# Kernel tuning notes

Measured on AMD Instinct MI355X. Metric: run time of the kernel, lower is better.

The kernel has to match this reference:

```python
"""One inference step (DEPTH layers) of a hybrid decoder trunk with Hymba-style parallel head groups.

Each layer: RMSNorm -> ONE combined input projection whose columns are split between
  group A: HGRN2 gated linear recurrence with state expansion (8 heads, key dim 128, value dim 128)
  group B: Conformer convolution module (GLU -> causal depthwise conv width 31 -> per-token
           group norm over channel groups -> swish)
-> concat over groups -> ONE output projection (which also acts as the Conformer's final
pointwise projection) -> residual; RMSNorm -> SwiGLU FFN -> residual. One final RMSNorm.
16 learned meta tokens are prepended to prompt sequences and dropped from y_prompt.

Inputs:
  x_prompt   (BATCH, SEQ, D_MODEL)
  x_sample   (DEC_BATCH, DEC_SEQ, D_MODEL)
  state_hgrn (DEPTH, DEC_BATCH, A_HEADS, A_DK, A_DV)   recurrent matrix state of group A
  state_conv (DEPTH, DEC_BATCH, CONV_W-1, B_WIDTH)     last 30 depthwise-conv input rows of group B
  + weights.
Outputs (tuple):
  y_prompt              (BATCH, SEQ, D_MODEL)
  y_sample              (DEC_BATCH, DEC_SEQ, D_MODEL)
  new_state_hgrn_prompt (DEPTH, BATCH, A_HEADS, A_DK, A_DV)
  new_state_conv_prompt (DEPTH, BATCH, CONV_W-1, B_WIDTH)
  new_state_hgrn_sample (DEPTH, DEC_BATCH, A_HEADS, A_DK, A_DV)
  new_state_conv_sample (DEPTH, DEC_BATCH, CONV_W-1, B_WIDTH)
"""
import jax, jax.numpy as jnp
from jax import lax

D_MODEL = 2048
BATCH = 4
SEQ = 2048
DEPTH = 1
DEC_BATCH = 128
DEC_SEQ = 1

N_META = 16
MIX_WIDTH = D_MODEL
A_WIDTH = MIX_WIDTH // 2
B_WIDTH = MIX_WIDTH - A_WIDTH
A_EXPAND = 128
A_HEADS = A_WIDTH // A_EXPAND
A_DK = A_EXPAND
A_DV = A_WIDTH // A_HEADS
CHUNK = 64
CONV_W = 31
B_GROUPS = 8
D_FF = -(-8 * D_MODEL // (3 * 256)) * 256
IN_COLS = 4 * A_WIDTH + 2 * B_WIDTH
EPS = 1e-6


def _rmsnorm(x, g):
    xf = x.astype(jnp.float32)
    y = xf * lax.rsqrt(jnp.mean(xf * xf, axis=-1, keepdims=True) + EPS)
    return (y * g.astype(jnp.float32)).astype(x.dtype)


def _gla_chunk(S0, q, k, v, logf):
    """Exact causal gated linear recurrence over one chunk.
    S_t = diag(f_t) S_{t-1} + k_t v_t^T,  o_t = S_t^T q_t.
    q,k,logf: (B,H,C,dk)  v: (B,H,C,dv)  S0: (B,H,dk,dv)"""
    C = q.shape[2]
    b = jnp.cumsum(logf, axis=2)
    mask = jnp.tril(jnp.ones((C, C), dtype=bool))[None, None, :, :, None]
    diff = b[:, :, :, None, :] - b[:, :, None, :, :]
    decay = jnp.exp(jnp.where(mask, diff, -jnp.inf))
    scores = jnp.einsum('bhtk,bhsk,bhtsk->bhts', q, k, decay)
    o = jnp.einsum('bhts,bhsv->bhtv', scores, v) + \
        jnp.einsum('bhtk,bhkv->bhtv', q * jnp.exp(b), S0)
    b_last = b[:, :, -1, :]
    S_new = jnp.exp(b_last)[..., None] * S0 + \
        jnp.einsum('bhsk,bhsv->bhkv', k * jnp.exp(b_last[:, :, None, :] - b), v)
    return o, S_new


def _hgrn_prompt(q, k, v, logf):
    """Prompt sequences: meta tokens form their own leading chunk, real tokens follow in CHUNK blocks."""
    B, H, T, _ = q.shape
    S0 = jnp.zeros((B, H, A_DK, A_DV), jnp.float32)
    o_meta, S = _gla_chunk(S0, q[:, :, :N_META], k[:, :, :N_META], v[:, :, :N_META], logf[:, :, :N_META])
    n_chunks = (T - N_META) // CHUNK

    def to_chunks(t):
        t = t[:, :, N_META:]
        return t.reshape(B, H, n_chunks, CHUNK, t.shape[-1]).transpose(2, 0, 1, 3, 4)

    def step(S_c, xs):
        qc, kc, vc, fc = xs
        o_c, S_n = _gla_chunk(S_c, qc, kc, vc, fc)
        return S_n, o_c

    S, o_rest = lax.scan(step, S, (to_chunks(q), to_chunks(k), to_chunks(v), to_chunks(logf)))
    o_rest = o_rest.transpose(1, 2, 0, 3, 4).reshape(B, H, n_chunks * CHUNK, A_DV)
    return jnp.concatenate([o_meta, o_rest], axis=2), S


def _layer(h, conv_buf, S0, is_prompt, lb, g_mix, w_in, hgrn_g, conv_w, conv_b, gn_g, gn_b,
           w_out, g_ffn, w_gate, w_up, w_down):
    B, T, _ = h.shape
    f32 = jnp.float32
    z = _rmsnorm(h, g_mix) @ w_in
    q, f, i, og, ga, gb = jnp.split(
        z, [A_WIDTH, 2 * A_WIDTH, 3 * A_WIDTH, 4 * A_WIDTH, 4 * A_WIDTH + B_WIDTH], axis=-1)

    def heads(t, d):
        return t.reshape(B, T, A_HEADS, d).transpose(0, 2, 1, 3).astype(f32)

    fgate = lb + (1.0 - lb) * jax.nn.sigmoid(f.astype(f32))
    qh = jax.nn.silu(heads(q, A_DK))
    kh = heads(1.0 - fgate, A_DK)
    logf = heads(jnp.log(fgate), A_DK)
    vh = heads(i, A_DV)
    if is_prompt:
        o, S_new = _hgrn_prompt(qh, kh, vh, logf)
    else:
        o, S_new = _gla_chunk(S0.astype(f32), qh, kh, vh, logf)
    o = o.transpose(0, 2, 1, 3)
    o = o * lax.rsqrt(jnp.mean(o * o, axis=-1, keepdims=True) + EPS) * hgrn_g.astype(f32).reshape(A_HEADS, A_DV)
    o_a = o.reshape(B, T, A_WIDTH) * jax.nn.silu(og.astype(f32))

    u = ga.astype(f32) * jax.nn.sigmoid(gb.astype(f32))
    ucat = jnp.concatenate([conv_buf.astype(f32), u], axis=1)
    c = lax.conv_general_dilated(ucat, conv_w.astype(f32)[:, None, :], window_strides=(1,),
                                 padding='VALID', dimension_numbers=('NWC', 'WIO', 'NWC'),
                                 feature_group_count=B_WIDTH) + conv_b.astype(f32)
    new_buf = ucat[:, -(CONV_W - 1):]
    cg = c.reshape(B, T, B_GROUPS, B_WIDTH // B_GROUPS)
    mu = jnp.mean(cg, axis=-1, keepdims=True)
    var = jnp.mean(jnp.square(cg - mu), axis=-1, keepdims=True)
    cn = ((cg - mu) * lax.rsqrt(var + EPS)).reshape(B, T, B_WIDTH) * gn_g.astype(f32) + gn_b.astype(f32)
    o_b = jax.nn.silu(cn)

    h = h + jnp.concatenate([o_a, o_b], axis=-1).astype(h.dtype) @ w_out

    hf = _rmsnorm(h, g_ffn)
    h = h + (jax.nn.silu(hf @ w_gate) * (hf @ w_up)) @ w_down
    return h, S_new, new_buf


def setup_inputs(seed: int = 0) -> dict:
    key = jax.random.key(seed)
    ks = jax.random.split(key, 20)
    n = jax.random.normal
    return {
        "x_prompt": n(ks[0], (BATCH, SEQ, D_MODEL), jnp.float32),
        "x_sample": n(ks[1], (DEC_BATCH, DEC_SEQ, D_MODEL), jnp.float32),
        "state_hgrn": 0.3 * n(ks[2], (DEPTH, DEC_BATCH, A_HEADS, A_DK, A_DV), jnp.float32),
        "state_conv": n(ks[3], (DEPTH, DEC_BATCH, CONV_W - 1, B_WIDTH), jnp.float32),
        "meta_tokens": n(ks[4], (N_META, D_MODEL), jnp.float32),
        "norm_mix_g": 1.0 + 0.02 * n(ks[5], (DEPTH, D_MODEL), jnp.float32),
        "w_in": n(ks[6], (DEPTH, D_MODEL, IN_COLS), jnp.float32) * D_MODEL ** -0.5,
        "lb_logits": 0.5 * n(ks[7], (DEPTH + 1, A_WIDTH), jnp.float32),
        "hgrn_norm_g": 1.0 + 0.02 * n(ks[8], (DEPTH, A_WIDTH), jnp.float32),
        "conv_w": n(ks[9], (DEPTH, CONV_W, B_WIDTH), jnp.float32) * CONV_W ** -0.5,
        "conv_b": 0.02 * n(ks[10], (DEPTH, B_WIDTH), jnp.float32),
        "gn_g": 1.0 + 0.02 * n(ks[11], (DEPTH, B_WIDTH), jnp.float32),
        "gn_b": 0.02 * n(ks[12], (DEPTH, B_WIDTH), jnp.float32),
        "w_out": n(ks[13], (DEPTH, MIX_WIDTH, D_MODEL), jnp.float32) * MIX_WIDTH ** -0.5,
        "norm_ffn_g": 1.0 + 0.02 * n(ks[14], (DEPTH, D_MODEL), jnp.float32),
        "w_ffn_gate": n(ks[15], (DEPTH, D_MODEL, D_FF), jnp.float32) * D_MODEL ** -0.5,
        "w_ffn_up": n(ks[16], (DEPTH, D_MODEL, D_FF), jnp.float32) * D_MODEL ** -0.5,
        "w_ffn_down": n(ks[17], (DEPTH, D_FF, D_MODEL), jnp.float32) * D_FF ** -0.5,
        "norm_final_g": 1.0 + 0.02 * n(ks[18], (D_MODEL,), jnp.float32),
    }


def reference(x_prompt, x_sample, state_hgrn, state_conv, meta_tokens, norm_mix_g, w_in, lb_logits,
              hgrn_norm_g, conv_w, conv_b, gn_g, gn_b, w_out, norm_ffn_g, w_ffn_gate, w_ffn_up,
              w_ffn_down, norm_final_g):
    lb_all = jnp.cumsum(jax.nn.softmax(lb_logits.astype(jnp.float32), axis=0), axis=0)

    hp = jnp.concatenate(
        [jnp.broadcast_to(meta_tokens.astype(x_prompt.dtype)[None], (x_prompt.shape[0], N_META, D_MODEL)), x_prompt],
        axis=1)
    hs = x_sample
    zero_buf = jnp.zeros((x_prompt.shape[0], CONV_W - 1, B_WIDTH), jnp.float32)

    sp_list, cp_list, ss_list, cs_list = [], [], [], []
    for l in range(DEPTH):
        p = (lb_all[l], norm_mix_g[l], w_in[l], hgrn_norm_g[l], conv_w[l], conv_b[l], gn_g[l], gn_b[l],
             w_out[l], norm_ffn_g[l], w_ffn_gate[l], w_ffn_up[l], w_ffn_down[l])
        hp, S_p, buf_p = _layer(hp, zero_buf, None, True, *p)
        hs, S_s, buf_s = _layer(hs, state_conv[l], state_hgrn[l], False, *p)
        sp_list.append(S_p.astype(x_prompt.dtype))
        cp_list.append(buf_p.astype(x_prompt.dtype))
        ss_list.append(S_s.astype(x_sample.dtype))
        cs_list.append(buf_s.astype(x_sample.dtype))

    y_prompt = _rmsnorm(hp, norm_final_g)[:, N_META:]
    y_sample = _rmsnorm(hs, norm_final_g)
    new_state_hgrn_prompt = jnp.stack(sp_list)
    new_state_conv_prompt = jnp.stack(cp_list)
    new_state_hgrn_sample = jnp.stack(ss_list)
    new_state_conv_sample = jnp.stack(cs_list)
    return (y_prompt, y_sample, new_state_hgrn_prompt, new_state_conv_prompt, new_state_hgrn_sample, new_state_conv_sample)
```

## Files before the change

kernel.hip:

```cpp
#include <hip/hip_runtime.h>
#include <hip/hip_cooperative_groups.h>
#include <cstdio>
#include <cstdint>
namespace cg = cooperative_groups;
namespace pg8 {
#define PG8_LAS __attribute__((address_space(3)))
typedef unsigned short bf16_t;
typedef short bf16x8 __attribute__((ext_vector_type(8)));
typedef float f32x4 __attribute__((ext_vector_type(4)));
typedef unsigned u32x4 __attribute__((ext_vector_type(4)));
constexpr int BM = 256, BK = 64, HALF = 128, HTB = HALF * BK * 2  , STAGE_BYTES = 8 * HTB, NXCD = 8, WGM = 8;

__host__ __device__ __forceinline__ int lds_byte(int r, int c) { const int st = (r >> 4) * 2 + (c >> 5), rr = r & 15, cc = c & 31, ob = rr * 64 + cc * 2; return st * 1024 + (ob ^ (((ob >> 9) & 1) << 5)); }
__host__ __device__ __forceinline__ void stage_rc(int b, int& R, int& C) { const int st = b / 1024, sb = b % 1024, swz = sb ^ (((sb >> 9) & 1) << 5); R = (st >> 1) * 16 + swz / 64; C = (st & 1) * 32 + (swz % 64) / 2; }
__host__ __device__ __forceinline__ int perm32(int rho) { const int n = rho >> 4, i = rho & 15; return 8 * (i >> 2) + 4 * n + (i & 3); }

struct Unit { int pm, pn, k0, nt; };
struct Gemm { const bf16_t* A; const bf16_t* Bt; int M, N, K; };

struct StaticOrder {
    int nM, nN, nwg, G, c, ntf;
    __host__ __device__ void init(int M, int N, int G_, int c_, int K_) { nM = M / BM; nN = N / BM; nwg = nM * nN; G = G_; c = c_; ntf = K_ / BK; }
    __host__ __device__ bool next(int i, Unit& u) const {
        const long L = (long)i * G + c; if (L >= nwg) return false;
// ... 407 lines not shown
    float* ctl = (float*)(ws + WS_CTL);
    for (int i = blockIdx.x * 512 + tid; i < AW; i += gridDim.x * 512) { const float l0 = a.in[I_LB][i], l1 = a.in[I_LB][AW + i]; const float mx = fmaxf(l0, l1);
        const float e0 = __expf(l0 - mx), e1 = __expf(l1 - mx); ctl[i] = e0 / (e0 + e1); }
    for (int i = blockIdx.x * 512 + tid; i < MP; i += gridDim.x * 512) { ctl[16384 + i] = 0.f; ctl[32768 + i] = 0.f; }
}

constexpr int L_KT2 = 2048, L_TOT = 0, L_QP = 2048, L_QT = 19456, L_KT = 36864, L_VT = 54272, L_ST = 72704, L_PM = 107520, L_OB = 19456;
constexpr int RS_K = 136, RS_S = 72;
__device__ __forceinline__ void chunk_rows(int it, int& rowbase, int& nvalid, int& col0) {
    const int c = it % NCHUNK, bh = it / NCHUNK, h = bh & 7, b = bh >> 3;
    col0 = h * 128;
    if (c == 0) { rowbase = b * TP; nvalid = NMETA; } else { rowbase = b * TP + NMETA + (c - 1) * 64; nvalid = 64; }
}
__device__ __forceinline__ bf16x8 lds_frag(const LAS unsigned char* p) { return *(const LAS bf16x8*)p; }

__device__ __forceinline__ void hgrn_local(const Args& a, LAS unsigned char* lds, int tid, int lane, int wave) {
    unsigned char* ws = a.ws;
    const float* LF = (const float*)(ws + WS_LF); const bf16* V = (const bf16*)(ws + WS_V);
    bf16* SB = (bf16*)(ws + WS_SB); float* AC = (float*)(ws + WS_AC);
    LAS float* tot = (LAS float*)(lds + L_TOT);
    const int c_ = tid & 127, seg = tid >> 7;
    for (int it = blockIdx.x; it < NITEM; it += gridDim.x) {
        int rowbase, nvalid, col0; chunk_rows(it, rowbase, nvalid, col0);
        float lf[16], pre[16];
#pragma unroll
        for (int i = 0; i < 16; ++i) { const int s = seg * 16 + i; lf[i] = s < nvalid ? LF[(size_t)(rowbase + s) * 1024 + col0 + c_] : 0.f; }
        float run = 0.f;
#pragma unroll
        for (int i = 0; i < 16; ++i) { run += lf[i]; pre[i] = run; }
        tot[seg * 128 + c_] = run;
        unsigned vv[8];
#pragma unroll
        for (int i = 0; i < 8; ++i) { const int s = seg * 16 + 2 * i;
            const unsigned lo = s < nvalid ? V[(size_t)(rowbase + s) * 1024 + col0 + c_] : 0u, hi = s + 1 < nvalid ? V[(size_t)(rowbase + s + 1) * 1024 + col0 + c_] : 0u;
            vv[i] = lo | (hi << 16); }
        __syncthreads();
        const float t0 = tot[c_], t1 = tot[128 + c_], t2 = tot[256 + c_], t3 = tot[384 + c_];
        const float off = seg == 0 ? 0.f : (seg == 1 ? t0 : (seg == 2 ? t0 + t1 : t0 + t1 + t2)), blast = (t0 + t1) + (t2 + t3);
        unsigned kk[8];
#pragma unroll
        for (int i = 0; i < 8; ++i) {
            const float k0 = (1.f - __expf(lf[2 * i])) * __expf(blast - (off + pre[2 * i])), k1 = (1.f - __expf(lf[2 * i + 1])) * __expf(blast - (off + pre[2 * i + 1]));
            kk[i] = pk2(k0, k1); }
        LAS unsigned char* kt = lds + L_KT2 + c_ * (RS_S * 2) + seg * 32;
        LAS unsigned char* vt = lds + L_VT + c_ * (RS_S * 2) + seg * 32;
        *(LAS v4u*)kt = (v4u){kk[0], kk[1], kk[2], kk[3]}; *(LAS v4u*)(kt + 16) = (v4u){kk[4], kk[5], kk[6], kk[7]};
        *(LAS v4u*)vt = (v4u){vv[0], vv[1], vv[2], vv[3]}; *(LAS v4u*)(vt + 16) = (v4u){vv[4], vv[5], vv[6], vv[7]};
        if (seg == 0) AC[(size_t)it * 128 + c_] = __expf(blast);
        __syncthreads();
        const int r = lane & 15, q = lane >> 4;
        f32x4 acc[8];
// ... 8 lines not shown
        }
        bf16* bt = SB + (size_t)it * 16384;
#pragma unroll
        for (int n = 0; n < 8; ++n) { v2u w; w.x = pk2(acc[n][0], acc[n][1]); w.y = pk2(acc[n][2], acc[n][3]);
            *(v2u*)(bt + (n * 16 + r) * 128 + wave * 16 + 4 * q) = w; }
        __syncthreads();
    }
}

__device__ __forceinline__ void hgrn_scan(const Args& a, int tid) {
    unsigned char* ws = a.ws; bf16* SB = (bf16*)(ws + WS_SB); const float* AC = (const float*)(ws + WS_AC);
    float* outS = a.out + O_SHP;
    for (int g = blockIdx.x * 512 + tid; g < NB * NH * 128 * 32; g += gridDim.x * 512) {
        const int bh = g >> 12, rem = g & 4095, v = rem >> 5, k4 = rem & 31;
        float S0 = 0.f, S1 = 0.f, S2 = 0.f, S3 = 0.f;
#pragma unroll 3
        for (int c = 0; c < NCHUNK; ++c) {
            const size_t it = (size_t)bh * NCHUNK + c;
            const f32x4 dec = *(const f32x4*)(AC + it * 128 + 4 * k4);
            v2u* p = (v2u*)(SB + it * 16384 + v * 128 + 4 * k4);
            const v2u bw = *p;
            v2u sw; sw.x = pk2(S0, S1); sw.y = pk2(S2, S3); *p = sw;
            S0 = dec[0] * S0 + bflo(bw.x); S1 = dec[1] * S1 + bfhi(bw.x); S2 = dec[2] * S2 + bflo(bw.y); S3 = dec[3] * S3 + bfhi(bw.y);
        }
        float* o = outS + ((size_t)bh * 128 + 4 * k4) * 128 + v;
        o[0] = S0; o[128] = S1; o[256] = S2; o[384] = S3;
    }
}

__device__ __forceinline__ void hgrn_out(const Args& a, LAS unsigned char* lds, int tid, int lane, int wave) {
    unsigned char* ws = a.ws;
    const float* LF = (const float*)(ws + WS_LF); const bf16* V = (const bf16*)(ws + WS_V); const bf16* Qs = (const bf16*)(ws + WS_QS); const bf16* G = (const bf16*)(ws + WS_G);
    const bf16* SB = (const bf16*)(ws + WS_SB); bf16* A2 = (bf16*)(ws + WS_A2); const float* hg = a.in[I_HG];
    LAS float* tot = (LAS float*)(lds + L_TOT);
    const int c_ = tid & 127, seg = tid >> 7;
    for (int it = blockIdx.x; it < NITEM; it += gridDim.x) {
        int rowbase, nvalid, col0; chunk_rows(it, rowbase, nvalid, col0);
        float lf[16], pre[16];
#pragma unroll
        for (int i = 0; i < 16; ++i) { const int s = seg * 16 + i; lf[i] = s < nvalid ? LF[(size_t)(rowbase + s) * 1024 + col0 + c_] : 0.f; }
        float run = 0.f;
#pragma unroll
        for (int i = 0; i < 16; ++i) { run += lf[i]; pre[i] = run; }
        tot[seg * 128 + c_] = run;
        unsigned vv[8];
#pragma unroll
        for (int i = 0; i < 8; ++i) { const int s = seg * 16 + 2 * i;
            const unsigned lo = s < nvalid ? V[(size_t)(rowbase + s) * 1024 + col0 + c_] : 0u, hi = s + 1 < nvalid ? V[(size_t)(rowbase + s + 1) * 1024 + col0 + c_] : 0u;
            vv[i] = lo | (hi << 16); }
        { LAS unsigned char* vt = lds + L_VT + c_ * (RS_S * 2) + seg * 32;
          *(LAS v4u*)vt = (v4u){vv[0], vv[1], vv[2], vv[3]}; *(LAS v4u*)(vt + 16) = (v4u){vv[4], vv[5], vv[6], vv[7]}; }
        { const v4u* sp = (const v4u*)(SB + (size_t)it * 16384);
#pragma unroll
          for (int j = 0; j < 4; ++j) { const int id = tid + 512 * j, v = id >> 4, kc = id & 15; *(LAS v4u*)(lds + L_ST + v * (RS_K * 2) + kc * 16) = sp[id]; } }
        float qv[16];
#pragma unroll
        for (int i = 0; i < 16; ++i) { const int s = seg * 16 + i; qv[i] = s < nvalid ? bf2f(Qs[(size_t)(rowbase + s) * 1024 + col0 + c_]) : 0.f; }
        __syncthreads();
        const float t0 = tot[c_], t1 = tot[128 + c_], t2 = tot[256 + c_];
        const float off = seg == 0 ? 0.f : (seg == 1 ? t0 : (seg == 2 ? t0 + t1 : t0 + t1 + t2)), bref = t0 + t1;
#pragma unroll
        for (int i = 0; i < 16; ++i) {
            const int s = seg * 16 + i; const float b = off + pre[i];
            const float qp = qv[i] * __expf(b), qt = qv[i] * __expf(fminf(b - bref, 80.f)), kt = (1.f - __expf(lf[i])) * __expf(fminf(bref - b, 80.f));
            ((LAS bf16*)(lds + L_QP))[s * RS_K + c_] = (bf16)f2bf(qp);
            ((LAS bf16*)(lds + L_QT))[s * RS_K + c_] = (bf16)f2bf(qt);
            ((LAS bf16*)(lds + L_KT))[s * RS_K + c_] = (bf16)f2bf(kt);
        }
        __syncthreads();
        const int r = lane & 15, q = lane >> 4;
        {
            const int sb = wave & 3, tb0 = (wave >> 2) * 2;
            f32x4 sc[2] = {(f32x4){0.f, 0.f, 0.f, 0.f}, (f32x4){0.f, 0.f, 0.f, 0.f}};
// ... 33 lines not shown
#pragma unroll
            for (int n = 0; n < 4; ++n)
#pragma unroll
                for (int j = 0; j < 4; ++j) ((LAS float*)(lds + L_OB))[(tb * 16 + 4 * q + j) * 132 + (nv0 + n) * 16 + r] = oc[n][j];
        }
        __syncthreads();
        {
            const int t = tid >> 3, part = tid & 7, v0 = part * 16;
            const LAS f32x4* op = (const LAS f32x4*)(lds + L_OB + (t * 132 + v0) * 4);
            f32x4 o4[4]; float ss = 0.f;
#pragma unroll
            for (int j = 0; j < 4; ++j) { o4[j] = op[j]; ss += (o4[j][0] * o4[j][0] + o4[j][1] * o4[j][1]) + (o4[j][2] * o4[j][2] + o4[j][3] * o4[j][3]); }
            ss += __shfl_xor(ss, 1); ss += __shfl_xor(ss, 2); ss += __shfl_xor(ss, 4);
            const float rstd = rsqrtf(ss * (1.f / 128.f) + EPS);
            if (t < nvalid) {
                const size_t row = (size_t)(rowbase + t);
                const v4u* gp = (const v4u*)(G + row * 1024 + col0 + v0); const f32x4* hp = (const f32x4*)(hg + col0 + v0);
                v4u* dst = (v4u*)(A2 + row * D + col0 + v0);
#pragma unroll
                for (int hhalf = 0; hhalf < 2; ++hhalf) { const v4u gw = gp[hhalf]; const f32x4 h0 = hp[2 * hhalf], h1 = hp[2 * hhalf + 1]; const f32x4 x0 = o4[2 * hhalf] * rstd * h0, x1 = o4[2 * hhalf + 1] * rstd * h1;
                    v4u w; w.x = pk2(x0[0] * bflo(gw.x), x0[1] * bfhi(gw.x)); w.y = pk2(x0[2] * bflo(gw.y), x0[3] * bfhi(gw.y));
                    w.z = pk2(x1[0] * bflo(gw.z), x1[1] * bfhi(gw.z)); w.w = pk2(x1[2] * bflo(gw.w), x1[3] * bfhi(gw.w));
                    dst[hhalf] = w; }
            }
        }
        __syncthreads();
    }
}

__device__ __forceinline__ void conv_prompt(const Args& a, LAS unsigned char* lds, int tid, int lane, int wave) {
    unsigned char* ws = a.ws; const bf16* U = (const bf16*)(ws + WS_U); bf16* A2 = (bf16*)(ws + WS_A2);
    const float* cw = a.in[I_CWT]; const float* cb = a.in[I_CB]; const float* gng = a.in[I_GNG]; const float* gnb = a.in[I_GNB];
    LAS float* red = (LAS float*)lds;
    constexpr int NTT = (TP + 31) / 32;
    for (int it = blockIdx.x; it < NB * NTT * 4; it += gridDim.x) {
        const int cbk = it & 3, tt = (it >> 2) % NTT, b = (it >> 2) / NTT;
        const int ch = cbk * 256 + (tid & 255), t0 = tt * 32 + (tid >> 8) * 16;
        float w[CW];
#pragma unroll
        for (int j = 0; j < CW; ++j) w[j] = cw[j * 1024 + ch];
        float uw[46];
#pragma unroll
        for (int j = 0; j < 46; ++j) { const int tok = t0 - 30 + j; uw[j] = (tok >= 0 && tok < TP) ? bf2f(U[(size_t)(b * TP + tok) * 1024 + ch]) : 0.f; }
        const float bias = cb[ch];
        float c[16];
#pragma unroll
        for (int i = 0; i < 16; ++i) { float s = bias;
#pragma unroll
            for (int j = 0; j < CW; ++j) s += w[j] * uw[i + j];
            c[i] = s; }
#pragma unroll
        for (int i = 0; i < 16; ++i) { const float s1 = wave_sum(c[i]), s2 = wave_sum(c[i] * c[i]); if (lane == 0) { red[(wave * 16 + i) * 2] = s1; red[(wave * 16 + i) * 2 + 1] = s2; } }
        __syncthreads();
        const float gg = gng[ch], gb = gnb[ch];
#pragma unroll
        for (int i = 0; i < 16; ++i) {
            const float s1 = red[(wave * 16 + i) * 2] + red[((wave ^ 1) * 16 + i) * 2], s2 = red[(wave * 16 + i) * 2 + 1] + red[((wave ^ 1) * 16 + i) * 2 + 1];
            const float mu = s1 * (1.f / 128.f), var = fmaxf(s2 * (1.f / 128.f) - mu * mu, 0.f);
            const float cn = (c[i] - mu) * rsqrtf(var + EPS) * gg + gb;
            const int tok = t0 + i;
            if (tok < TP) A2[(size_t)(b * TP + tok) * D + 1024 + ch] = (bf16)f2bf(siluf_(cn));
        }
        __syncthreads();
    }
    float* o = a.out + O_SCP;
    for (int i = blockIdx.x * 512 + tid; i < NB * 30 * 1024; i += gridDim.x * 512) { const int ch = i & 1023, j = (i >> 10) % 30, b = (i >> 10) / 30;
        o[i] = bf2f(U[(size_t)(b * TP + TP - 30 + j) * 1024 + ch]); }
}
__device__ __forceinline__ void conv_sample(const Args& a, LAS unsigned char* lds, int tid, int lane, int wave) {
    unsigned char* ws = a.ws; const bf16* U = (const bf16*)(ws + WS_U); bf16* A2 = (bf16*)(ws + WS_A2);
    const float* cw = a.in[I_CWT]; const float* cb = a.in[I_CB]; const float* gng = a.in[I_GNG]; const float* gnb = a.in[I_GNB];
    const float* sc = a.in[I_SC]; float* o = a.out + O_SCS;
    LAS float* red = (LAS float*)lds;
    for (int it = blockIdx.x; it < NS * 2; it += gridDim.x) {
        const int sb = it >> 1, ch = (it & 1) * 512 + tid;
        const float* st = sc + (size_t)sb * 30 * 1024 + ch; float* ot = o + (size_t)sb * 30 * 1024 + ch;
        const float un = bf2f(U[(size_t)(MPROMPT + sb) * 1024 + ch]);
        float s = cb[ch];
#pragma unroll
        for (int j = 0; j < 30; ++j) { const float x = st[j * 1024]; s += cw[j * 1024 + ch] * x; if (j >= 1) ot[(j - 1) * 1024] = x; }
        s += cw[30 * 1024 + ch] * un; ot[29 * 1024] = un;
        const float s1 = wave_sum(s), s2 = wave_sum(s * s);
        if (lane == 0) { red[wave * 2] = s1; red[wave * 2 + 1] = s2; }
        __syncthreads();
        const float a1 = red[wave * 2] + red[(wave ^ 1) * 2], a2 = red[wave * 2 + 1] + red[(wave ^ 1) * 2 + 1];
        const float mu = a1 * (1.f / 128.f), var = fmaxf(a2 * (1.f / 128.f) - mu * mu, 0.f);
        const float cn = (s - mu) * rsqrtf(var + EPS) * gng[ch] + gnb[ch];
        A2[(size_t)(MPROMPT + sb) * D + 1024 + ch] = (bf16)f2bf(siluf_(cn));
        __syncthreads();
    }
}
__device__ __forceinline__ void hgrn_sample(const Args& a, LAS unsigned char* lds, int tid, int lane, int wave) {
    unsigned char* ws = a.ws;
    const float* LF = (const float*)(ws + WS_LF); const bf16* V = (const bf16*)(ws + WS_V); const bf16* Qs = (const bf16*)(ws + WS_QS); const bf16* G = (const bf16*)(ws + WS_G);
    bf16* A2 = (bf16*)(ws + WS_A2); const float* hg = a.in[I_HG]; const float* S0 = a.in[I_SH]; float* So = a.out + O_SHS;
    LAS float* qf = (LAS float*)lds;
    LAS float* red = (LAS float*)(lds + 4096);
    LAS float* r2 = (LAS float*)(lds + 4096 + 8192);
    for (int it = blockIdx.x; it < NS * NH; it += gridDim.x) {
        const int sb = it >> 3, h = it & 7; const size_t row = (size_t)(MPROMPT + sb);
        if (tid < 128) { const size_t idx = row * 1024 + h * 128 + tid; const float f = __expf(LF[idx]);
            qf[tid] = bf2f(Qs[idx]); qf[128 + tid] = f; qf[256 + tid] = 1.f - f; qf[384 + tid] = bf2f(V[idx]); }
        __syncthreads();
        const int v4 = tid & 31, ks = tid >> 5;
        const f32x4 vv = *(const LAS f32x4*)(qf + 384 + 4 * v4);
        const float* sp = S0 + (size_t)it * 16384; float* so = So + (size_t)it * 16384;
        f32x4 o = (f32x4){0.f, 0.f, 0.f, 0.f};
#pragma unroll
        for (int i = 0; i < 8; ++i) { const int k = ks * 8 + i; const f32x4 s = *(const f32x4*)(sp + k * 128 + 4 * v4);
            const f32x4 sn = s * qf[128 + k] + vv * qf[256 + k]; *(f32x4*)(so + k * 128 + 4 * v4) = sn; o += sn * qf[k]; }
        *(LAS f32x4*)(red + ks * 128 + 4 * v4) = o;
        __syncthreads();
        float ov = 0.f;
        if (tid < 128) {
#pragma unroll
            for (int j = 0; j < 16; ++j) ov += red[j * 128 + tid];
            const float ss = wave_sum(ov * ov); if (lane == 0) r2[wave] = ss; }
        __syncthreads();
        if (tid < 128) { const float rstd = rsqrtf((r2[0] + r2[1]) * (1.f / 128.f) + EPS); const size_t idx = row * 1024 + h * 128 + tid;
            A2[row * D + h * 128 + tid] = (bf16)f2bf(ov * rstd * hg[h * 128 + tid] * bf2f(G[idx])); }
        __syncthreads();
    }
}

__device__ __forceinline__ void final_norm(const Args& a, int lane, int wave) {
    RowMap R{a.in[I_XP], a.in[I_XS], a.in[I_META], a.out};
    const f32x4* g = (const f32x4*)a.in[I_GFIN]; const float* part = (const float*)(a.ws + WS_PART);
    for (int m = blockIdx.x * 8 + wave; m < MREAL; m += gridDim.x * 8) {
        float* dst = out_row(R, m); if (!dst) continue;
        f32x4* p = (f32x4*)dst + lane;
        f32x4 v[8];
#pragma unroll
        for (int j = 0; j < 8; ++j) v[j] = p[64 * j];
        if (m >= MAIN_ROWS) {
            for (int s = 0; s < NSLICE; ++s) { const f32x4* q = (const f32x4*)(part + ((size_t)s * 256 + (m - MAIN_ROWS)) * D) + lane;
#pragma unroll
                for (int j = 0; j < 8; ++j) v[j] += q[64 * j]; }
// ... 99 lines not shown
#define SEAM(k) do { if (IN(k) && IN((k) + 1)) { for (int rep_ = 0; rep_ < REP_SYNC; ++rep_) xcd_barrier(bar); } } while (0)
    RowMap R{args.in[I_XP], args.in[I_XS], args.in[I_META], args.out};
    if (lo < 0) grid.sync();
    if (tid < 64) ((LAS unsigned*)(lds + LDS_MISC))[tid] = 0u;
    __syncthreads();
    XcdBarrier bar; bar.bar = (unsigned*)(ws + WS_BAR); bar.x = 0; bar.st = nullptr;
    if (hi - lo > 1) bar = xcd_barrier_post((unsigned*)(ws + WS_BAR), (volatile LAS unsigned*)(lds + LDS_MISC) + 8);
    if (IN(0)) { for (int rep = 0; rep < REP_P0; ++rep) p0_prologue(args, lds, tid, lane, wave); }
    SEAM(0);
    if (IN(1)) for (int rep = 0; rep < REP_G1; ++rep) {
        pg8::Gemm g{(const bf16*)(ws + WS_XN), (const bf16*)(ws + WS_WIN), MP, NIN, D}; pg8::StaticOrder S; S.init(MP, NIN, gridDim.x, (int)blockIdx.x, D);
        EpiIn E{(bf16*)(ws + WS_QS), (float*)(ws + WS_LF), (bf16*)(ws + WS_V), (bf16*)(ws + WS_G), (bf16*)(ws + WS_U), (const float*)(ws + WS_CTL)};
        pg8::gemm_phase<EpiIn, pg8::StaticOrder, true, true>(lds, g, S, E);
    }
    SEAM(1);
    if (IN(2)) for (int rep = 0; rep < REP_P2; ++rep) { hgrn_local(args, lds, tid, lane, wave); conv_prompt(args, lds, tid, lane, wave); conv_sample(args, lds, tid, lane, wave); hgrn_sample(args, lds, tid, lane, wave); }
    SEAM(2);
    if (IN(3)) { hgrn_scan(args, tid); }
    SEAM(3);
    if (IN(4)) for (int rep = 0; rep < REP_P2; ++rep) { hgrn_out(args, lds, tid, lane, wave); }
    SEAM(4);
    if (IN(5)) {
        pg8::Gemm g{(const bf16*)(ws + WS_A2), (const bf16*)(ws + WS_WOUT), MP, D, D}; pg8::StaticOrder S; S.init(MP, D, gridDim.x, (int)blockIdx.x, D);
        EpiOut E{R, (bf16*)(ws + WS_XN), args.in[I_GFFN], (float*)(ws + WS_CTL) + 16384};
        pg8::gemm_phase<EpiOut, pg8::StaticOrder, true, true>(lds, g, S, E);
    }
    SEAM(5);
    if (IN(6)) {
        pg8::Gemm g{(const bf16*)(ws + WS_XN), (const bf16*)(ws + WS_WGU), MP, 2 * FF, D}; pg8::StaticOrder S; S.init(MP, 2 * FF, gridDim.x, (int)blockIdx.x, D);
        EpiGU E{(const float*)(ws + WS_CTL) + 16384, (bf16*)(ws + WS_A4)};
        pg8::gemm_phase<EpiGU, pg8::StaticOrder, true, true>(lds, g, S, E);
// ... 10 lines not shown
#undef SEAM
}

#ifndef MK_N_LAUNCHES
#define MK_N_LAUNCHES 1
#endif
extern "C" void kernel_launch(void* const* d_in, const int* in_sizes, int n_in, void* d_out, int out_size, void* d_ws, size_t ws_size, hipStream_t stream) {
    static int grid = 0;
    if (grid == 0) {
        if (n_in != 19 || (size_t)out_size != O_END || ws_size < WS_END) { fprintf(stderr, "kernel_launch: unexpected shapes: n_in %d out %d ws %zu (need %zu)\n", n_in, out_size, ws_size, (size_t)WS_END); grid = -1; return; }
        int dev = 0, cus = 0, per_cu = 0;
        if (hipGetDevice(&dev) != hipSuccess || hipDeviceGetAttribute(&cus, hipDeviceAttributeMultiprocessorCount, dev) != hipSuccess) { grid = -1; return; }
        if (hipFuncSetAttribute((const void*)hymba_fwd, hipFuncAttributeMaxDynamicSharedMemorySize, LDS_BYTES) != hipSuccess) { fprintf(stderr, "kernel_launch: hipFuncSetAttribute failed\n"); grid = -1; return; }
        if (hipOccupancyMaxActiveBlocksPerMultiprocessor(&per_cu, (const void*)hymba_fwd, 512, LDS_BYTES) != hipSuccess || per_cu < 1) { fprintf(stderr, "kernel_launch: occupancy query failed (%d)\n", per_cu); (void)hipGetLastError(); grid = -1; return; }
        grid = cus * per_cu;
        fprintf(stderr, "kernel_launch: grid %d (%d CUs x %d)\n", grid, cus, per_cu);
    }
    if (grid < 0) return;
    if (hipMemsetAsync((char*)d_ws + WS_BAR, 0, BAR_BYTES, stream) != hipSuccess) { fprintf(stderr, "kernel_launch: memset failed\n"); return; }
    Args a{};
    for (int i = 0; i < 19; ++i) a.in[i] = (const float*)d_in[i];
    a.out = (float*)d_out; a.ws = (unsigned char*)d_ws;
#if MK_N_LAUNCHES == 1
    a.ph_lo = 0; a.ph_hi = NPHASE;
    void* kargs[] = {&a};
    hipError_t e = hipLaunchCooperativeKernel((const void*)hymba_fwd, dim3(grid), dim3(512), kargs, LDS_BYTES, stream);
    if (e != hipSuccess) fprintf(stderr, "kernel_launch: cooperative launch failed: %s (grid %d)\n", hipGetErrorString(e), grid);
#else
    for (int p = 0; p < NPHASE; ++p) { a.ph_lo = p; a.ph_hi = p + 1; hipLaunchKernelGGL(hymba_fwd, dim3(grid), dim3(512), LDS_BYTES, stream, a); }
#endif
// ... 2 lines not shown
```

Measured before the change: 1.282 ms.

## Prefetch next-item loads in HGRN/conv stages and wave-level sample kernels

Adds register prefetching of the next work item's global loads across the barrier in hgrn_local, hgrn_out and conv_prompt, so memory latency overlaps with the current item's compute. conv_prompt now pins each block to a channel block, keeps weights in registers and computes the group-norm statistics through an LDS transpose instead of wave reductions. The sample-path conv and HGRN steps are rewritten as per-wave kernels using readlane broadcasts with no block barriers, run concurrently on separate waves. The scan loop unroll factor is raised. This costs more registers, which may reduce occupancy, and requires the grid to be a multiple of 4.

After: 1.186 ms. 1.08x faster.

```diff
diff --git a/kernel.hip b/kernel.hip
--- a/kernel.hip
+++ b/kernel.hip
@@ -445,27 +445,35 @@
 }
 __device__ __forceinline__ bf16x8 lds_frag(const LAS unsigned char* p) { return *(const LAS bf16x8*)p; }
 
+
+__device__ __forceinline__ void hl_load(const float* LF, const bf16* V, int it, int c_, int seg, float (&lf)[16], unsigned short (&vr)[16]) {
+    int rowbase, nvalid, col0; chunk_rows(it, rowbase, nvalid, col0);
+    const size_t base = (size_t)(rowbase + seg * 16) * 1024 + col0 + c_;
+#pragma unroll
+    for (int i = 0; i < 16; ++i) { lf[i] = LF[base + (size_t)i * 1024]; vr[i] = V[base + (size_t)i * 1024]; }
+}
 __device__ __forceinline__ void hgrn_local(const Args& a, LAS unsigned char* lds, int tid, int lane, int wave) {
     unsigned char* ws = a.ws;
     const float* LF = (const float*)(ws + WS_LF); const bf16* V = (const bf16*)(ws + WS_V);
     bf16* SB = (bf16*)(ws + WS_SB); float* AC = (float*)(ws + WS_AC);
     LAS float* tot = (LAS float*)(lds + L_TOT);
-    const int c_ = tid & 127, seg = tid >> 7;
-    for (int it = blockIdx.x; it < NITEM; it += gridDim.x) {
+    const int c_ = tid & 127, seg = tid >> 7, G = gridDim.x;
+    float nlf[16]; unsigned short nvr[16];
+    int it = blockIdx.x;
+    if (it < NITEM) hl_load(LF, V, it, c_, seg, nlf, nvr);
+    for (; it < NITEM; it += G) {
         int rowbase, nvalid, col0; chunk_rows(it, rowbase, nvalid, col0);
-        float lf[16], pre[16];
-#pragma unroll
-        for (int i = 0; i < 16; ++i) { const int s = seg * 16 + i; lf[i] = s < nvalid ? LF[(size_t)(rowbase + s) * 1024 + col0 + c_] : 0.f; }
+        float lf[16], pre[16]; unsigned vv[8];
+#pragma unroll
+        for (int i = 0; i < 16; ++i) lf[i] = (seg * 16 + i) < nvalid ? nlf[i] : 0.f;
+#pragma unroll
+        for (int i = 0; i < 8; ++i) { const int s = seg * 16 + 2 * i; vv[i] = (s < nvalid ? (unsigned)nvr[2 * i] : 0u) | ((s + 1 < nvalid ? (unsigned)nvr[2 * i + 1] : 0u) << 16); }
         float run = 0.f;
 #pragma unroll
         for (int i = 0; i < 16; ++i) { run += lf[i]; pre[i] = run; }
         tot[seg * 128 + c_] = run;
-        unsigned vv[8];
-#pragma unroll
-        for (int i = 0; i < 8; ++i) { const int s = seg * 16 + 2 * i;
-            const unsigned lo = s < nvalid ? V[(size_t)(rowbase + s) * 1024 + col0 + c_] : 0u, hi = s + 1 < nvalid ? V[(size_t)(rowbase + s + 1) * 1024 + col0 + c_] : 0u;
-            vv[i] = lo | (hi << 16); }
         __syncthreads();
+        if (it + G < NITEM) hl_load(LF, V, it + G, c_, seg, nlf, nvr);
         const float t0 = tot[c_], t1 = tot[128 + c_], t2 = tot[256 + c_], t3 = tot[384 + c_];
         const float off = seg == 0 ? 0.f : (seg == 1 ? t0 : (seg == 2 ? t0 + t1 : t0 + t1 + t2)), blast = (t0 + t1) + (t2 + t3);
         unsigned kk[8];
@@ -504,7 +512,7 @@
     for (int g = blockIdx.x * 512 + tid; g < NB * NH * 128 * 32; g += gridDim.x * 512) {
         const int bh = g >> 12, rem = g & 4095, v = rem >> 5, k4 = rem & 31;
         float S0 = 0.f, S1 = 0.f, S2 = 0.f, S3 = 0.f;
-#pragma unroll 3
+#pragma unroll 11
         for (int c = 0; c < NCHUNK; ++c) {
             const size_t it = (size_t)bh * NCHUNK + c;
             const f32x4 dec = *(const f32x4*)(AC + it * 128 + 4 * k4);
@@ -518,35 +526,50 @@
     }
 }
 
+struct HoPre { float lf[16]; unsigned short vr[16], qr[16]; v4u st[4]; v4u g[2]; f32x4 hg[4]; };
+__device__ __forceinline__ void ho_load(const float* LF, const bf16* V, const bf16* Qs, const bf16* G, const bf16* SB, const float* hgp, int it, int tid, HoPre& P) {
+    int rowbase, nvalid, col0; chunk_rows(it, rowbase, nvalid, col0);
+    const int c_ = tid & 127, seg = tid >> 7;
+    const size_t base = (size_t)(rowbase + seg * 16) * 1024 + col0 + c_;
+#pragma unroll
+    for (int i = 0; i < 16; ++i) { P.lf[i] = LF[base + (size_t)i * 1024]; P.vr[i] = V[base + (size_t)i * 1024]; P.qr[i] = Qs[base + (size_t)i * 1024]; }
+    const v4u* sp = (const v4u*)(SB + (size_t)it * 16384);
+#pragma unroll
+    for (int j = 0; j < 4; ++j) P.st[j] = sp[tid + 512 * j];
+    const int t = tid >> 3, v0 = (tid & 7) * 16;
+    const v4u* gp = (const v4u*)(G + (size_t)(rowbase + t) * 1024 + col0 + v0); P.g[0] = gp[0]; P.g[1] = gp[1];
+    const f32x4* hp = (const f32x4*)(hgp + col0 + v0);
+#pragma unroll
+    for (int j = 0; j < 4; ++j) P.hg[j] = hp[j];
+}
 __device__ __forceinline__ void hgrn_out(const Args& a, LAS unsigned char* lds, int tid, int lane, int wave) {
     unsigned char* ws = a.ws;
     const float* LF = (const float*)(ws + WS_LF); const bf16* V = (const bf16*)(ws + WS_V); const bf16* Qs = (const bf16*)(ws + WS_QS); const bf16* G = (const bf16*)(ws + WS_G);
     const bf16* SB = (const bf16*)(ws + WS_SB); bf16* A2 = (bf16*)(ws + WS_A2); const float* hg = a.in[I_HG];
     LAS float* tot = (LAS float*)(lds + L_TOT);
-    const int c_ = tid & 127, seg = tid >> 7;
-    for (int it = blockIdx.x; it < NITEM; it += gridDim.x) {
+    const int c_ = tid & 127, seg = tid >> 7, Gd = gridDim.x;
+    HoPre P;
+    int it = blockIdx.x;
+    if (it < NITEM) ho_load(LF, V, Qs, G, SB, hg, it, tid, P);
+    for (; it < NITEM; it += Gd) {
         int rowbase, nvalid, col0; chunk_rows(it, rowbase, nvalid, col0);
-        float lf[16], pre[16];
-#pragma unroll
-        for (int i = 0; i < 16; ++i) { const int s = seg * 16 + i; lf[i] = s < nvalid ? LF[(size_t)(rowbase + s) * 1024 + col0 + c_] : 0.f; }
+        float lf[16], pre[16], qv[16];
+#pragma unroll
+        for (int i = 0; i < 16; ++i) { const bool ok = (seg * 16 + i) < nvalid; lf[i] = ok ? P.lf[i] : 0.f; qv[i] = ok ? bf2f(P.qr[i]) : 0.f; }
         float run = 0.f;
 #pragma unroll
         for (int i = 0; i < 16; ++i) { run += lf[i]; pre[i] = run; }
         tot[seg * 128 + c_] = run;
-        unsigned vv[8];
-#pragma unroll
-        for (int i = 0; i < 8; ++i) { const int s = seg * 16 + 2 * i;
-            const unsigned lo = s < nvalid ? V[(size_t)(rowbase + s) * 1024 + col0 + c_] : 0u, hi = s + 1 < nvalid ? V[(size_t)(rowbase + s + 1) * 1024 + col0 + c_] : 0u;
-            vv[i] = lo | (hi << 16); }
-        { LAS unsigned char* vt = lds + L_VT + c_ * (RS_S * 2) + seg * 32;
+        { unsigned vv[8];
+#pragma unroll
+          for (int i = 0; i < 8; ++i) { const int s = seg * 16 + 2 * i; vv[i] = (s < nvalid ? (unsigned)P.vr[2 * i] : 0u) | ((s + 1 < nvalid ? (unsigned)P.vr[2 * i + 1] : 0u) << 16); }
+          LAS unsigned char* vt = lds + L_VT + c_ * (RS_S * 2) + seg * 32;
           *(LAS v4u*)vt = (v4u){vv[0], vv[1], vv[2], vv[3]}; *(LAS v4u*)(vt + 16) = (v4u){vv[4], vv[5], vv[6], vv[7]}; }
-        { const v4u* sp = (const v4u*)(SB + (size_t)it * 16384);
-#pragma unroll
-          for (int j = 0; j < 4; ++j) { const int id = tid + 512 * j, v = id >> 4, kc = id & 15; *(LAS v4u*)(lds + L_ST + v * (RS_K * 2) + kc * 16) = sp[id]; } }
-        float qv[16];
-#pragma unroll
-        for (int i = 0; i < 16; ++i) { const int s = seg * 16 + i; qv[i] = s < nvalid ? bf2f(Qs[(size_t)(rowbase + s) * 1024 + col0 + c_]) : 0.f; }
+#pragma unroll
+        for (int j = 0; j < 4; ++j) { const int id = tid + 512 * j, v = id >> 4, kc = id & 15; *(LAS v4u*)(lds + L_ST + v * (RS_K * 2) + kc * 16) = P.st[j]; }
+        const v4u gw0 = P.g[0], gw1 = P.g[1]; const f32x4 hg0 = P.hg[0], hg1 = P.hg[1], hg2 = P.hg[2], hg3 = P.hg[3];
         __syncthreads();
+        if (it + Gd < NITEM) ho_load(LF, V, Qs, G, SB, hg, it + Gd, tid, P);
         const float t0 = tot[c_], t1 = tot[128 + c_], t2 = tot[256 + c_];
         const float off = seg == 0 ? 0.f : (seg == 1 ? t0 : (seg == 2 ? t0 + t1 : t0 + t1 + t2)), bref = t0 + t1;
 #pragma unroll
@@ -610,113 +633,134 @@
             ss += __shfl_xor(ss, 1); ss += __shfl_xor(ss, 2); ss += __shfl_xor(ss, 4);
             const float rstd = rsqrtf(ss * (1.f / 128.f) + EPS);
             if (t < nvalid) {
-                const size_t row = (size_t)(rowbase + t);
-                const v4u* gp = (const v4u*)(G + row * 1024 + col0 + v0); const f32x4* hp = (const f32x4*)(hg + col0 + v0);
-                v4u* dst = (v4u*)(A2 + row * D + col0 + v0);
-#pragma unroll
-                for (int hhalf = 0; hhalf < 2; ++hhalf) { const v4u gw = gp[hhalf]; const f32x4 h0 = hp[2 * hhalf], h1 = hp[2 * hhalf + 1]; const f32x4 x0 = o4[2 * hhalf] * rstd * h0, x1 = o4[2 * hhalf + 1] * rstd * h1;
-                    v4u w; w.x = pk2(x0[0] * bflo(gw.x), x0[1] * bfhi(gw.x)); w.y = pk2(x0[2] * bflo(gw.y), x0[3] * bfhi(gw.y));
-                    w.z = pk2(x1[0] * bflo(gw.z), x1[1] * bfhi(gw.z)); w.w = pk2(x1[2] * bflo(gw.w), x1[3] * bfhi(gw.w));
-                    dst[hhalf] = w; }
+                v4u* dst = (v4u*)(A2 + (size_t)(rowbase + t) * D + col0 + v0);
+                { const f32x4 x0 = o4[0] * rstd * hg0, x1 = o4[1] * rstd * hg1; v4u w;
+                  w.x = pk2(x0[0] * bflo(gw0.x), x0[1] * bfhi(gw0.x)); w.y = pk2(x0[2] * bflo(gw0.y), x0[3] * bfhi(gw0.y));
+                  w.z = pk2(x1[0] * bflo(gw0.z), x1[1] * bfhi(gw0.z)); w.w = pk2(x1[2] * bflo(gw0.w), x1[3] * bfhi(gw0.w)); dst[0] = w; }
+                { const f32x4 x0 = o4[2] * rstd * hg2, x1 = o4[3] * rstd * hg3; v4u w;
+                  w.x = pk2(x0[0] * bflo(gw1.x), x0[1] * bfhi(gw1.x)); w.y = pk2(x0[2] * bflo(gw1.y), x0[3] * bfhi(gw1.y));
+                  w.z = pk2(x1[0] * bflo(gw1.z), x1[1] * bfhi(gw1.z)); w.w = pk2(x1[2] * bflo(gw1.w), x1[3] * bfhi(gw1.w)); dst[1] = w; }
             }
         }
         __syncthreads();
     }
 }
 
+constexpr int L_CT = 0, L_CS = 34816, CT_RS = 260;
+__device__ __forceinline__ void cp_load(const bf16* U, int pr, int ch, int half, unsigned short (&ur)[46]) {
+    constexpr int NTT = (TP + 31) / 32;
+    const int tt = pr % NTT, b = pr / NTT, t0 = tt * 32 + half * 16;
+#pragma unroll
+    for (int j = 0; j < 46; ++j) { int tok = t0 - 30 + j; tok = tok < 0 ? 0 : (tok > TP - 1 ? TP - 1 : tok); ur[j] = U[(size_t)(b * TP + tok) * 1024 + ch]; }
+}
 __device__ __forceinline__ void conv_prompt(const Args& a, LAS unsigned char* lds, int tid, int lane, int wave) {
     unsigned char* ws = a.ws; const bf16* U = (const bf16*)(ws + WS_U); bf16* A2 = (bf16*)(ws + WS_A2);
-    const float* cw = a.in[I_CWT]; const float* cb = a.in[I_CB]; const float* gng = a.in[I_GNG]; const float* gnb = a.in[I_GNB];
-    LAS float* red = (LAS float*)lds;
-    constexpr int NTT = (TP + 31) / 32;
-    for (int it = blockIdx.x; it < NB * NTT * 4; it += gridDim.x) {
-        const int cbk = it & 3, tt = (it >> 2) % NTT, b = (it >> 2) / NTT;
-        const int ch = cbk * 256 + (tid & 255), t0 = tt * 32 + (tid >> 8) * 16;
+    const float* cw = a.in[I_CWT];
+    constexpr int NTT = (TP + 31) / 32, NPR = NB * NTT;
+    LAS float* CT = (LAS float*)(lds + L_CT); LAS float* CS = (LAS float*)(lds + L_CS);
+    {
+        const int cbk = blockIdx.x & 3, cl = tid & 255, ch = cbk * 256 + cl, half = tid >> 8, stride = gridDim.x >> 2;
         float w[CW];
 #pragma unroll
         for (int j = 0; j < CW; ++j) w[j] = cw[j * 1024 + ch];
-        float uw[46];
-#pragma unroll
-        for (int j = 0; j < 46; ++j) { const int tok = t0 - 30 + j; uw[j] = (tok >= 0 && tok < TP) ? bf2f(U[(size_t)(b * TP + tok) * 1024 + ch]) : 0.f; }
-        const float bias = cb[ch];
-        float c[16];
-#pragma unroll
-        for (int i = 0; i < 16; ++i) { float s = bias;
-#pragma unroll
-            for (int j = 0; j < CW; ++j) s += w[j] * uw[i + j];
-            c[i] = s; }
-#pragma unroll
-        for (int i = 0; i < 16; ++i) { const float s1 = wave_sum(c[i]), s2 = wave_sum(c[i] * c[i]); if (lane == 0) { red[(wave * 16 + i) * 2] = s1; red[(wave * 16 + i) * 2 + 1] = s2; } }
-        __syncthreads();
-        const float gg = gng[ch], gb = gnb[ch];
-#pragma unroll
-        for (int i = 0; i < 16; ++i) {
-            const float s1 = red[(wave * 16 + i) * 2] + red[((wave ^ 1) * 16 + i) * 2], s2 = red[(wave * 16 + i) * 2 + 1] + red[((wave ^ 1) * 16 + i) * 2 + 1];
-            const float mu = s1 * (1.f / 128.f), var = fmaxf(s2 * (1.f / 128.f) - mu * mu, 0.f);
-            const float cn = (c[i] - mu) * rsqrtf(var + EPS) * gg + gb;
-            const int tok = t0 + i;
-            if (tok < TP) A2[(size_t)(b * TP + tok) * D + 1024 + ch] = (bf16)f2bf(siluf_(cn));
-        }
-        __syncthreads();
+        const float bias = a.in[I_CB][ch], gg = a.in[I_GNG][ch], gb = a.in[I_GNB][ch];
+        unsigned short ur[46];
+        int pr = blockIdx.x >> 2;
+        if (pr < NPR) cp_load(U, pr, ch, half, ur);
+        for (; pr < NPR; pr += stride) {
+            const int tt = pr % NTT, b = pr / NTT, t0 = tt * 32 + half * 16;
+            float uw[46];
+#pragma unroll
+            for (int j = 0; j < 46; ++j) { const int tok = t0 - 30 + j; uw[j] = (tok >= 0 && tok < TP) ? bf2f(ur[j]) : 0.f; }
+            float c[16];
+#pragma unroll
+            for (int i = 0; i < 16; ++i) { float s = bias;
+#pragma unroll
+                for (int j = 0; j < CW; ++j) s += w[j] * uw[i + j];
+                c[i] = s; CT[(half * 16 + i) * CT_RS + cl] = s; }
+            __syncthreads();
+            if (pr + stride < NPR) cp_load(U, pr + stride, ch, half, ur);
+            {
+                const int tok = tid >> 4, sub = tid & 15;
+                const LAS f32x4* p = (const LAS f32x4*)(CT + tok * CT_RS + sub * 16);
+                float s1 = 0.f, s2 = 0.f;
+#pragma unroll
+                for (int k = 0; k < 4; ++k) { const f32x4 x = p[k]; s1 += (x[0] + x[1]) + (x[2] + x[3]); s2 += (x[0] * x[0] + x[1] * x[1]) + (x[2] * x[2] + x[3] * x[3]); }
+                s1 += __shfl_xor(s1, 1); s2 += __shfl_xor(s2, 1); s1 += __shfl_xor(s1, 2); s2 += __shfl_xor(s2, 2); s1 += __shfl_xor(s1, 4); s2 += __shfl_xor(s2, 4);
+                if ((tid & 7) == 0) { const float mu = s1 * (1.f / 128.f), var = fmaxf(s2 * (1.f / 128.f) - mu * mu, 0.f);
+                    CS[(tok * 2 + (sub >> 3)) * 2] = mu; CS[(tok * 2 + (sub >> 3)) * 2 + 1] = rsqrtf(var + EPS); }
+            }
+            __syncthreads();
+            const int grp = cl >> 7;
+#pragma unroll
+            for (int i = 0; i < 16; ++i) {
+                const int tl = half * 16 + i; const float mu = CS[(tl * 2 + grp) * 2], rs = CS[(tl * 2 + grp) * 2 + 1];
+                const float cn = (c[i] - mu) * rs * gg + gb;
+                const int tok = t0 + i;
+                if (tok < TP) A2[(size_t)(b * TP + tok) * D + 1024 + ch] = (bf16)f2bf(siluf_(cn));
+            }
+        }
     }
     float* o = a.out + O_SCP;
     for (int i = blockIdx.x * 512 + tid; i < NB * 30 * 1024; i += gridDim.x * 512) { const int ch = i & 1023, j = (i >> 10) % 30, b = (i >> 10) / 30;
         o[i] = bf2f(U[(size_t)(b * TP + TP - 30 + j) * 1024 + ch]); }
 }
-__device__ __forceinline__ void conv_sample(const Args& a, LAS unsigned char* lds, int tid, int lane, int wave) {
+__device__ __forceinline__ void conv_sample_wave(const Args& a, int item, int lane) {
     unsigned char* ws = a.ws; const bf16* U = (const bf16*)(ws + WS_U); bf16* A2 = (bf16*)(ws + WS_A2);
-    const float* cw = a.in[I_CWT]; const float* cb = a.in[I_CB]; const float* gng = a.in[I_GNG]; const float* gnb = a.in[I_GNB];
-    const float* sc = a.in[I_SC]; float* o = a.out + O_SCS;
-    LAS float* red = (LAS float*)lds;
-    for (int it = blockIdx.x; it < NS * 2; it += gridDim.x) {
-        const int sb = it >> 1, ch = (it & 1) * 512 + tid;
-        const float* st = sc + (size_t)sb * 30 * 1024 + ch; float* ot = o + (size_t)sb * 30 * 1024 + ch;
-        const float un = bf2f(U[(size_t)(MPROMPT + sb) * 1024 + ch]);
-        float s = cb[ch];
-#pragma unroll
-        for (int j = 0; j < 30; ++j) { const float x = st[j * 1024]; s += cw[j * 1024 + ch] * x; if (j >= 1) ot[(j - 1) * 1024] = x; }
-        s += cw[30 * 1024 + ch] * un; ot[29 * 1024] = un;
-        const float s1 = wave_sum(s), s2 = wave_sum(s * s);
-        if (lane == 0) { red[wave * 2] = s1; red[wave * 2 + 1] = s2; }
-        __syncthreads();
-        const float a1 = red[wave * 2] + red[(wave ^ 1) * 2], a2 = red[wave * 2 + 1] + red[(wave ^ 1) * 2 + 1];
-        const float mu = a1 * (1.f / 128.f), var = fmaxf(a2 * (1.f / 128.f) - mu * mu, 0.f);
-        const float cn = (s - mu) * rsqrtf(var + EPS) * gng[ch] + gnb[ch];
-        A2[(size_t)(MPROMPT + sb) * D + 1024 + ch] = (bf16)f2bf(siluf_(cn));
-        __syncthreads();
-    }
-}
-__device__ __forceinline__ void hgrn_sample(const Args& a, LAS unsigned char* lds, int tid, int lane, int wave) {
+    typedef float f32x2 __attribute__((ext_vector_type(2)));
+    const int sb = item >> 3, ch = (item & 7) * 128 + 2 * lane;
+    const float* cw = a.in[I_CWT] + ch; const float* st = a.in[I_SC] + (size_t)sb * 30 * 1024 + ch; float* ot = a.out + O_SCS + (size_t)sb * 30 * 1024 + ch;
+    const unsigned uw = *(const unsigned*)(U + (size_t)(MPROMPT + sb) * 1024 + ch);
+    f32x2 x[30];
+#pragma unroll
+    for (int j = 0; j < 30; ++j) x[j] = *(const f32x2*)(st + j * 1024);
+    f32x2 s = *(const f32x2*)(a.in[I_CB] + ch);
+#pragma unroll
+    for (int j = 0; j < 30; ++j) { s += *(const f32x2*)(cw + j * 1024) * x[j]; if (j >= 1) *(f32x2*)(ot + (j - 1) * 1024) = x[j]; }
+    const f32x2 un = (f32x2){bflo(uw), bfhi(uw)};
+    s += *(const f32x2*)(cw + 30 * 1024) * un; *(f32x2*)(ot + 29 * 1024) = un;
+    const float s1 = wave_sum(s[0] + s[1]), s2 = wave_sum(s[0] * s[0] + s[1] * s[1]);
+    const float mu = s1 * (1.f / 128.f), rs = rsqrtf(fmaxf(s2 * (1.f / 128.f) - mu * mu, 0.f) + EPS);
+    const f32x2 gg = *(const f32x2*)(a.in[I_GNG] + ch), gb = *(const f32x2*)(a.in[I_GNB] + ch);
+    const float c0 = (s[0] - mu) * rs * gg[0] + gb[0], c1 = (s[1] - mu) * rs * gg[1] + gb[1];
+    *(unsigned*)(A2 + (size_t)(MPROMPT + sb) * D + 1024 + ch) = pk2(siluf_(c0), siluf_(c1));
+}
+__device__ __forceinline__ void hgrn_sample_wave(const Args& a, int item, int lane) {
     unsigned char* ws = a.ws;
+    typedef float f32x2 __attribute__((ext_vector_type(2)));
     const float* LF = (const float*)(ws + WS_LF); const bf16* V = (const bf16*)(ws + WS_V); const bf16* Qs = (const bf16*)(ws + WS_QS); const bf16* G = (const bf16*)(ws + WS_G);
-    bf16* A2 = (bf16*)(ws + WS_A2); const float* hg = a.in[I_HG]; const float* S0 = a.in[I_SH]; float* So = a.out + O_SHS;
-    LAS float* qf = (LAS float*)lds;
-    LAS float* red = (LAS float*)(lds + 4096);
-    LAS float* r2 = (LAS float*)(lds + 4096 + 8192);
-    for (int it = blockIdx.x; it < NS * NH; it += gridDim.x) {
-        const int sb = it >> 3, h = it & 7; const size_t row = (size_t)(MPROMPT + sb);
-        if (tid < 128) { const size_t idx = row * 1024 + h * 128 + tid; const float f = __expf(LF[idx]);
-            qf[tid] = bf2f(Qs[idx]); qf[128 + tid] = f; qf[256 + tid] = 1.f - f; qf[384 + tid] = bf2f(V[idx]); }
-        __syncthreads();
-        const int v4 = tid & 31, ks = tid >> 5;
-        const f32x4 vv = *(const LAS f32x4*)(qf + 384 + 4 * v4);
-        const float* sp = S0 + (size_t)it * 16384; float* so = So + (size_t)it * 16384;
-        f32x4 o = (f32x4){0.f, 0.f, 0.f, 0.f};
-#pragma unroll
-        for (int i = 0; i < 8; ++i) { const int k = ks * 8 + i; const f32x4 s = *(const f32x4*)(sp + k * 128 + 4 * v4);
-            const f32x4 sn = s * qf[128 + k] + vv * qf[256 + k]; *(f32x4*)(so + k * 128 + 4 * v4) = sn; o += sn * qf[k]; }
-        *(LAS f32x4*)(red + ks * 128 + 4 * v4) = o;
-        __syncthreads();
-        float ov = 0.f;
-        if (tid < 128) {
-#pragma unroll
-            for (int j = 0; j < 16; ++j) ov += red[j * 128 + tid];
-            const float ss = wave_sum(ov * ov); if (lane == 0) r2[wave] = ss; }
-        __syncthreads();
-        if (tid < 128) { const float rstd = rsqrtf((r2[0] + r2[1]) * (1.f / 128.f) + EPS); const size_t idx = row * 1024 + h * 128 + tid;
-            A2[row * D + h * 128 + tid] = (bf16)f2bf(ov * rstd * hg[h * 128 + tid] * bf2f(G[idx])); }
-        __syncthreads();
-    }
+    bf16* A2 = (bf16*)(ws + WS_A2);
+    const int sb = item >> 3, h = item & 7; const size_t rb = (size_t)(MPROMPT + sb) * 1024 + h * 128;
+    const float* sp = a.in[I_SH] + (size_t)item * 16384 + 2 * lane; float* so = a.out + O_SHS + (size_t)item * 16384 + 2 * lane;
+    float qa[2], fa[2], ka[2];
+#pragma unroll
+    for (int hh = 0; hh < 2; ++hh) { const float f = __expf(LF[rb + hh * 64 + lane]); qa[hh] = bf2f(Qs[rb + hh * 64 + lane]); fa[hh] = f; ka[hh] = 1.f - f; }
+    const unsigned vw = *(const unsigned*)(V + rb + 2 * lane);
+    const f32x2 vv = (f32x2){bflo(vw), bfhi(vw)};
+    f32x2 o = (f32x2){0.f, 0.f};
+#pragma unroll
+    for (int hh = 0; hh < 2; ++hh) {
+#pragma unroll 16
+        for (int k = 0; k < 64; ++k) {
+            const float qk = __builtin_bit_cast(float, __builtin_amdgcn_readlane(__builtin_bit_cast(int, qa[hh]), k));
+            const float fk = __builtin_bit_cast(float, __builtin_amdgcn_readlane(__builtin_bit_cast(int, fa[hh]), k));
+            const float kk = __builtin_bit_cast(float, __builtin_amdgcn_readlane(__builtin_bit_cast(int, ka[hh]), k));
+            const f32x2 s = *(const f32x2*)(sp + (hh * 64 + k) * 128);
+            const f32x2 sn = s * fk + vv * kk;
+            *(f32x2*)(so + (hh * 64 + k) * 128) = sn;
+            o += sn * qk;
+        }
+    }
+    const float ss = wave_sum(o[0] * o[0] + o[1] * o[1]);
+    const float rstd = rsqrtf(ss * (1.f / 128.f) + EPS);
+    const unsigned gw = *(const unsigned*)(G + rb + 2 * lane);
+    const f32x2 hgv = *(const f32x2*)(a.in[I_HG] + h * 128 + 2 * lane);
+    *(unsigned*)(A2 + (size_t)(MPROMPT + sb) * D + h * 128 + 2 * lane) = pk2(o[0] * rstd * hgv[0] * bflo(gw), o[1] * rstd * hgv[1] * bfhi(gw));
+}
+__device__ __forceinline__ void sample_stage(const Args& a, int lane, int wave) {
+    const int nw = gridDim.x * 4;
+    if (wave < 4) { for (int it = blockIdx.x * 4 + wave; it < NS * NH; it += nw) hgrn_sample_wave(a, it, lane); }
+    else          { for (int it = blockIdx.x * 4 + (wave - 4); it < NS * 8; it += nw) conv_sample_wave(a, it, lane); }
 }
 
 __device__ __forceinline__ void final_norm(const Args& a, int lane, int wave) {
@@ -846,7 +890,7 @@
         pg8::gemm_phase<EpiIn, pg8::StaticOrder, true, true>(lds, g, S, E);
     }
     SEAM(1);
-    if (IN(2)) for (int rep = 0; rep < REP_P2; ++rep) { hgrn_local(args, lds, tid, lane, wave); conv_prompt(args, lds, tid, lane, wave); conv_sample(args, lds, tid, lane, wave); hgrn_sample(args, lds, tid, lane, wave); }
+    if (IN(2)) for (int rep = 0; rep < REP_P2; ++rep) { hgrn_local(args, lds, tid, lane, wave); conv_prompt(args, lds, tid, lane, wave); sample_stage(args, lane, wave); }
     SEAM(2);
     if (IN(3)) { hgrn_scan(args, tid); }
     SEAM(3);
@@ -887,6 +931,7 @@
         if (hipFuncSetAttribute((const void*)hymba_fwd, hipFuncAttributeMaxDynamicSharedMemorySize, LDS_BYTES) != hipSuccess) { fprintf(stderr, "kernel_launch: hipFuncSetAttribute failed\n"); grid = -1; return; }
         if (hipOccupancyMaxActiveBlocksPerMultiprocessor(&per_cu, (const void*)hymba_fwd, 512, LDS_BYTES) != hipSuccess || per_cu < 1) { fprintf(stderr, "kernel_launch: occupancy query failed (%d)\n", per_cu); (void)hipGetLastError(); grid = -1; return; }
         grid = cus * per_cu;
+        if (grid % 4 != 0) { fprintf(stderr, "kernel_launch: grid %d is not a multiple of 4\n", grid); grid = -1; return; }
         fprintf(stderr, "kernel_launch: grid %d (%d CUs x %d)\n", grid, cus, per_cu);
     }
     if (grid < 0) return;
```
